# Performance work log

Measured on AMD Instinct MI355X. Metric: run time of the kernel, lower is better.

Reference implementation:

```python
import math
import jax
import jax.numpy as jnp
from jax import lax

D_MODEL = 1024
BATCH = 16
SEQ = 256
DEPTH = 4
DEC_BATCH = 8
DEC_SEQ = 2048
PAST_LEN = 512

GRID_W = 64
N_BRANCH = 4
BRANCH_W = D_MODEL // 4
HEAD_DIM = 64
Q_BLOCK = 128
NA_HEADS = BRANCH_W // HEAD_DIM
NA_WIN_R = 8
NA_WIN_C = 16
SWA_HEADS = BRANCH_W // HEAD_DIM
SWA_KV_HEADS = SWA_HEADS // 2
SWA_WINDOW = 128
SWA_BLOCK = 128
HY_WIDTH = BRANCH_W
HY_ORDER = 2
HY_FREQS = 16
HY_EMB = 1 + 2 * HY_FREQS
HY_HIDDEN = 64
HY_MIN_DECAY = 3.07
HY_MAX_DECAY = 15.35
DIFF_HD = 32
DIFF_HEADS = BRANCH_W // (2 * DIFF_HD)
D_FF = 128 * ((8 * D_MODEL // 3 + 127) // 128)
ROPE_BASE = 10000.0
EPS = 1e-6
NEG = -1e30
N_MOD = 9
NA_W = 3 * NA_HEADS * HEAD_DIM
SWA_QW = SWA_HEADS * HEAD_DIM
SWA_KVW = SWA_KV_HEADS * HEAD_DIM
SWA_W = SWA_QW + 2 * SWA_KVW
HY_IN_W = 3 * HY_WIDTH
DIFF_W = 3 * DIFF_HEADS * 2 * DIFF_HD
GATE_W = N_BRANCH * D_MODEL
SPLIT_IDX = (NA_W, NA_W + SWA_W, NA_W + SWA_W + HY_IN_W, NA_W + SWA_W + HY_IN_W + DIFF_W)
IN_W = SPLIT_IDX[-1] + GATE_W


F32 = jnp.float32


def rmsnorm(x, g):
    xf = x.astype(F32)
    y = xf * lax.rsqrt(jnp.mean(xf * xf, axis=-1, keepdims=True) + EPS)
    return (y * g.astype(F32)).astype(x.dtype)


def swiglu(h, w1, w3, w2):
    return (jax.nn.silu(h @ w1) * (h @ w3)) @ w2


def to_heads(t, n):
    B, L, _ = t.shape
    return t.reshape(B, L, n, -1).transpose(0, 2, 1, 3)


def from_heads(t):
    B, H, L, d = t.shape
    return t.transpose(0, 2, 1, 3).reshape(B, L, H * d)


def expand_kv(t):
    return jnp.repeat(t, SWA_HEADS // SWA_KV_HEADS, axis=1)


def rope_tables(L, dh):
    nf = dh // 4
    t = jnp.arange(L)
    freqs = ROPE_BASE ** (-jnp.arange(nf, dtype=F32) / nf)
    ang_r = (t // GRID_W).astype(F32)[:, None] * freqs
    ang_c = (t % GRID_W).astype(F32)[:, None] * freqs
    return (jnp.cos(ang_r), jnp.sin(ang_r), jnp.cos(ang_c), jnp.sin(ang_c))


def apply_rope(x, tabs):
    cr, sr, cc, sc = tabs
    nf = x.shape[-1] // 4
    xf = x.astype(F32)

    def rot(xa, cos, sin):
        a, b = xa[..., :nf], xa[..., nf:]
        return jnp.concatenate([a * cos - b * sin, b * cos + a * sin], axis=-1)

    half = 2 * nf
    out = jnp.concatenate([rot(xf[..., :half], cr, sr), rot(xf[..., half:], cc, sc)], axis=-1)
    return out.astype(x.dtype)


def rope_pair(x, tabs):
    return jnp.concatenate([apply_rope(x[..., :DIFF_HD], tabs), apply_rope(x[..., DIFF_HD:], tabs)], axis=-1)


def dense_attention(q, k, v, sink):
    B, H, Lq, d = q.shape
    nb = Lq // Q_BLOCK
    scale = d ** -0.5
    qb = jnp.moveaxis(q.reshape(B, H, nb, Q_BLOCK, d), 2, 0)

    def block(qi):
        s = jnp.einsum('bhqd,bhkd->bhqk', qi, k).astype(F32) * scale
        if sink is None:
            p = jax.nn.softmax(s, axis=-1)
        else:
            s_sink = jnp.broadcast_to(sink.astype(F32)[None, :, None, None], s.shape[:-1] + (1,))
            p = jax.nn.softmax(jnp.concatenate([s, s_sink], axis=-1), axis=-1)[..., :-1]
        return jnp.einsum('bhqk,bhkd->bhqd', p.astype(v.dtype), v)

    o = lax.map(block, qb)
    return jnp.moveaxis(o, 0, 2).reshape(B, H, Lq, v.shape[-1])


def diff_attention(q, k, v, lam):
    B, H, Lq, _ = q.shape
    Lk = k.shape[2]
    nb = Lq // Q_BLOCK
    scale = DIFF_HD ** -0.5
    qb = jnp.moveaxis(q.reshape(B, H, nb, Q_BLOCK, 2, DIFF_HD), 2, 0)
    kk = k.reshape(B, H, Lk, 2, DIFF_HD)

    def block(qi):
        s = jnp.einsum('bhqmd,bhkmd->bhmqk', qi, kk).astype(F32) * scale
        p = jax.nn.softmax(s, axis=-1)
        a = p[:, :, 0] - lam * p[:, :, 1]
        return jnp.einsum('bhqk,bhkd->bhqd', a.astype(v.dtype), v)

    o = lax.map(block, qb)
    return jnp.moveaxis(o, 0, 2).reshape(B, H, Lq, v.shape[-1])


def neighbourhood_attention(q, k, v, kc, vc, rpb):
    B, H, L, d = q.shape
    R = L // GRID_W
    kh = min(NA_WIN_R, R)
    scale = d ** -0.5
    qg = q.reshape(B, H, R, GRID_W, d)
    r = jnp.arange(R)
    rows = jnp.clip(r - kh // 2, 0, R - kh)[:, None] + jnp.arange(kh)[None, :]
    k_win = k.reshape(B, H, R, GRID_W, d)[:, :, rows]
    v_win = v.reshape(B, H, R, GRID_W, d)[:, :, rows]
    col = jnp.arange(GRID_W)
    c0 = jnp.clip(col - NA_WIN_C // 2, 0, GRID_W - NA_WIN_C)
    col_ok = (col[None, :] >= c0[:, None]) & (col[None, :] < c0[:, None] + NA_WIN_C)
    d_row = rows - r[:, None] + (NA_WIN_R - 1)
    d_col = jnp.clip(col[None, :] - col[:, None] + (NA_WIN_C - 1), 0, 2 * NA_WIN_C - 2)
    bias = rpb.astype(F32)[:, d_row[:, None, :, None], d_col[None, :, None, :]]
    s = jnp.einsum('bhrqd,bhrjkd->bhrqjk', qg, k_win).astype(F32) * scale + bias[None]
    s = jnp.where(col_ok[:, None, :], s, NEG).reshape(B, H, R, GRID_W, kh * GRID_W)
    s_ctx = jnp.einsum('bhrqd,bhcd->bhrqc', qg, kc).astype(F32) * scale
    p = jax.nn.softmax(jnp.concatenate([s, s_ctx], axis=-1), axis=-1).astype(v.dtype)
    nw = kh * GRID_W
    p_win = p[..., :nw].reshape(B, H, R, GRID_W, kh, GRID_W)
    o = jnp.einsum('bhrqjk,bhrjkd->bhrqd', p_win, v_win) + jnp.einsum('bhrqc,bhcd->bhrqd', p[..., nw:], vc)
    return o.reshape(B, H, L, d)


def window_attention(q, k, v, kc, vc, sink):
    B, H, L, d = q.shape
    nb = L // SWA_BLOCK
    scale = d ** -0.5
    pad = ((0, 0), (0, 0), (SWA_BLOCK, SWA_BLOCK), (0, 0))

    def band(t):
        tb = jnp.pad(t, pad).reshape(B, H, nb + 2, SWA_BLOCK, d)
        return jnp.concatenate([tb[:, :, :-2], tb[:, :, 1:-1], tb[:, :, 2:]], axis=3)

    k_b, v_b = band(k), band(v)
    qb = q.reshape(B, H, nb, SWA_BLOCK, d)
    q_pos = jnp.arange(nb)[:, None] * SWA_BLOCK + jnp.arange(SWA_BLOCK)[None, :]
    k_pos = jnp.arange(nb)[:, None] * SWA_BLOCK - SWA_BLOCK + jnp.arange(3 * SWA_BLOCK)[None, :]
    kp = k_pos[:, None, :]
    ok = (kp >= 0) & (kp < L) & (jnp.abs(kp - q_pos[:, :, None]) <= SWA_WINDOW)
    s = jnp.einsum('bhnqd,bhnkd->bhnqk', qb, k_b).astype(F32) * scale
    s = jnp.where(ok, s, NEG)
    s_ctx = jnp.einsum('bhnqd,bhcd->bhnqc', qb, kc).astype(F32) * scale
    s_sink = jnp.broadcast_to(sink.astype(F32)[None, :, None, None, None], (B, H, nb, SWA_BLOCK, 1))
    p = jax.nn.softmax(jnp.concatenate([s, s_ctx, s_sink], axis=-1), axis=-1).astype(v.dtype)
    nk = 3 * SWA_BLOCK
    Lc = kc.shape[2]
    o = jnp.einsum('bhnqk,bhnkd->bhnqd', p[..., :nk], v_b) + jnp.einsum('bhnqc,bhcd->bhnqd', p[..., nk:nk + Lc], vc)
    return o.reshape(B, H, L, d)


def hyena_filters(L, lp):
    tn = jnp.arange(L, dtype=F32) / L
    ang = 2.0 * math.pi * tn[:, None] * jnp.arange(1, HY_FREQS + 1, dtype=F32)[None, :]
    z = jnp.concatenate([tn[:, None], jnp.cos(ang), jnp.sin(ang)], axis=-1)
    w = lp['hy_sin_freq'].astype(F32)
    g = jnp.sin(w * (z @ lp['hy_w1'].astype(F32) + lp['hy_b1'].astype(F32)))
    g = jnp.sin(w * (g @ lp['hy_w2'].astype(F32) + lp['hy_b2'].astype(F32)))
    hfil = (g @ lp['hy_w3'].astype(F32)).reshape(L, HY_ORDER, 2, HY_WIDTH)
    rate = jnp.exp(lp['hy_log_decay'].astype(F32)).reshape(HY_ORDER, 2, HY_WIDTH)
    hfil = hfil * jnp.exp(-rate[None] * tn[:, None, None, None])
    full = jnp.concatenate([hfil[:, :, 0], jnp.zeros((1, HY_ORDER, HY_WIDTH), F32), hfil[1:, :, 1][::-1]], axis=0)
    return full / (jnp.sum(jnp.abs(full), axis=0, keepdims=True) + EPS)


def hyena(u, lp):
    B, L, _ = u.shape
    w = lp['hy_short_w']
    up = jnp.pad(u, ((0, 0), (1, 1), (0, 0)))
    z = up[:, :L] * w[0] + up[:, 1:L + 1] * w[1] + up[:, 2:] * w[2] + lp['hy_short_b']
    v, x1, x2 = jnp.split(z, 3, axis=-1)
    filt_f = jnp.fft.rfft(hyena_filters(L, lp), axis=0)
    y = v.astype(F32)
    for o, gate in enumerate((x1, x2)):
        yf = jnp.fft.rfft(y, n=2 * L, axis=1)
        conv = jnp.fft.irfft(yf * filt_f[None, :, o], n=2 * L, axis=1)[:, :L]
        y = gate.astype(F32) * (conv + lp['hy_skip'][o].astype(F32) * y)
    return y.astype(u.dtype)


def token_mixing(h, lp, l, ctx_cache):
    B, L, _ = h.shape
    proj = h @ lp['w_in']
    na_in, swa_in, hy_in, diff_in, gate_in = jnp.split(proj, list(SPLIT_IDX), axis=-1)
    na_q, na_k, na_v = [to_heads(t, NA_HEADS) for t in jnp.split(na_in, 3, axis=-1)]
    swa_q = to_heads(swa_in[..., :SWA_QW], SWA_HEADS)
    swa_k = to_heads(swa_in[..., SWA_QW:SWA_QW + SWA_KVW], SWA_KV_HEADS)
    swa_v = to_heads(swa_in[..., SWA_QW + SWA_KVW:], SWA_KV_HEADS)
    d_q, d_k, d_v = [to_heads(t, DIFF_HEADS) for t in jnp.split(diff_in, 3, axis=-1)]
    lam_init = 0.8 - 0.6 * math.exp(-0.3 * l)
    lvec = lp['diff_lambda'].astype(F32)
    lam = jnp.exp(jnp.sum(lvec[0] * lvec[1])) - jnp.exp(jnp.sum(lvec[2] * lvec[3])) + lam_init
    sink = lp['swa_sink']
    if ctx_cache is None:
        a_o = dense_attention(na_q, na_k, na_v, None)
        b_o = dense_attention(swa_q, expand_kv(swa_k), expand_kv(swa_v), sink)
        d_o = diff_attention(d_q, d_k, d_v, lam)
        ctx_out = (na_k, na_v, swa_k, swa_v, d_k, d_v)
    else:
        ck_na, cv_na, ck_swa, cv_swa, ck_d, cv_d = ctx_cache
# ... rest of the reference not shown
```

## Files before the change

kernel.hip:

```cpp
#include <hip/hip_runtime.h>
#include <hip/hip_cooperative_groups.h>
#include <cstdio>
#include <cstdint>
namespace cg = cooperative_groups;

#define LAS __attribute__((address_space(3)))
typedef unsigned short bf16_t;
typedef short bf16x8 __attribute__((ext_vector_type(8)));
typedef float f32x4 __attribute__((ext_vector_type(4)));
typedef float f32x2 __attribute__((ext_vector_type(2)));
typedef unsigned u32x4 __attribute__((ext_vector_type(4)));
typedef unsigned u32x2 __attribute__((ext_vector_type(2)));

constexpr int DM = 1024, DFF = 2816, INW = 6912, PROJW = 2816, GATEW = 4096;
constexpr int M_CTX = 4096, M_DEC = 16384, M_TOT = 20480;
constexpr int NLAYER = 4;
constexpr float EPSF = 1e-6f;
constexpr float LOG2E = 1.4426950408889634f;
constexpr size_t O_Y = 0, O_NAK = 20971520, O_NAV = 25165824, O_SWK = 29360128, O_SWV = 31457280, O_DFK = 33554432, O_DFV = 37748736;
enum { I_XP = 0, I_XS, I_CNAK, I_CNAV, I_CSWK, I_CSWV, I_CDFK, I_CDFV, I_C, I_CCTX, I_WADA, I_BADA, I_NF1, I_NMIX, I_NF2, I_FNORM,
       I_F1W1, I_F1W3, I_F1W2, I_F2W1, I_F2W3, I_F2W2, I_WIN, I_WBR, I_WOUT, I_RPB, I_SINK, I_HSW, I_HSB, I_HW1, I_HB1, I_HW2, I_HB2, I_HW3,
       I_HSF, I_HLD, I_HSKIP, I_DLAM, I_DSUB, N_IN };

constexpr size_t MiB = 1u << 20;
// ... 12 lines not shown
constexpr size_t WS_PROJ = 376 * MiB;
constexpr size_t WS_TR = 486 * MiB;
constexpr size_t WS_CK = 541 * MiB;
constexpr size_t WS_HFIL = 551 * MiB;
constexpr size_t WS_END = 560 * MiB;
constexpr int TRW = 1408;
constexpr size_t CK_NA = 0, CK_SW = 1048576, CK_DF = 1572864, CK_HALF = 2621440;
constexpr int LDS_BYTES = 147456;

struct Params { const float* in[N_IN]; float* out; unsigned char* ws; int ph_lo, ph_hi; };
struct Ctx { float* out; unsigned char* ws; };
constexpr size_t WS_TAB = 3 * MiB + 65536;
__device__ __forceinline__ const float* inp(const unsigned char* ws, int i) {
    const unsigned long long v = __hip_atomic_load((const unsigned long long*)(ws + WS_TAB) + i, __ATOMIC_RELAXED, __HIP_MEMORY_SCOPE_AGENT);
    const unsigned lo = __builtin_amdgcn_readfirstlane((unsigned)v), hi = __builtin_amdgcn_readfirstlane((unsigned)(v >> 32));
    return (const float*)(((unsigned long long)hi << 32) | lo);
}


__device__ __forceinline__ unsigned cvt_pk_bf16(float lo, float hi) { unsigned r; asm volatile("v_cvt_pk_bf16_f32 %0, %1, %2" : "=v"(r) : "v"(lo), "v"(hi)); return r; }
__device__ __forceinline__ float bf2f(unsigned short v) { return __uint_as_float(((unsigned)v) << 16); }
__device__ __forceinline__ float bflo(unsigned v) { return __uint_as_float(v << 16); }
__device__ __forceinline__ float bfhi(unsigned v) { return __uint_as_float(v & 0xffff0000u); }
__device__ __forceinline__ bf16_t f2bf1(float f) { return (bf16_t)(cvt_pk_bf16(f, 0.f) & 0xffffu); }
__device__ __forceinline__ float fast_exp2(float x) { return __builtin_amdgcn_exp2f(x); }
__device__ __forceinline__ float fast_rcp(float x) { return __builtin_amdgcn_rcpf(x); }
__device__ __forceinline__ float sigmoidf_(float x) { return fast_rcp(1.f + fast_exp2(-x * LOG2E)); }
__device__ __forceinline__ float wave_sum(float v) {
#pragma unroll
    for (int o = 1; o < 64; o <<= 1) v += __shfl_xor(v, o);
    return v;
// ... 460 lines not shown
        } else {
            const int base = pi < 320 ? 2048 : 2304, pj = pi < 320 ? pi - 192 : pi - 320, hh = pj >> 4, w = pj & 15, i = w & 7;
            const float f = fast_exp2(-(float)i * (13.287712379549449f / 8.f));
            a = base + hh * 32 + (w < 8 ? i : 16 + i); bofs = 8; ang = (w < 8 ? (float)gr : (float)gc) * f;
        }
        bf16_t* pa = PROJ + (size_t)(M_CTX + rowd) * PROJW + a;
        const float xa = bf2f(pa[0]), xb = bf2f(pa[bofs]);
        const float cs = __cosf(ang), sn = __sinf(ang);
        pa[0] = f2bf1(xa * cs - xb * sn); pa[bofs] = f2bf1(xb * cs + xa * sn);
    }
}

struct AttnState { float m, l; f32x4 o[4]; };
__device__ __forceinline__ f32x4 mfma16(bf16x8 a, bf16x8 b, f32x4 c) { return __builtin_amdgcn_mfma_f32_16x16x32_bf16(a, b, c, 0, 0, 0); }

struct Seg { const bf16_t* kb; const bf16_t* vt; int kstride, vstride, n; };
struct MaskP { const float* rp0; int qc, c0, kcol0, qt, ks0; };

template <int KS>
__device__ __forceinline__ void load_frags(const Seg& s0, const Seg& s1, int step, bf16x8 (&kf)[2 * KS], bf16x8 (&vf)[4]) {
    if (step < s0.n) {
        const bf16_t* kp = s0.kb + (size_t)step * s0.kstride; const bf16_t* vp = s0.vt + (size_t)step * s0.vstride;
#pragma unroll
        for (int ks = 0; ks < KS; ++ks) { kf[2 * ks] = *(const bf16x8*)(kp + ks * 32); kf[2 * ks + 1] = *(const bf16x8*)(kp + 4 * PROJW + ks * 32); }
#pragma unroll
        for (int nt = 0; nt < 4; ++nt) vf[nt] = *(const bf16x8*)(vp + (size_t)nt * 16 * M_TOT);
    } else {
        const int j = step - s0.n;
        const bf16_t* kp = s1.kb + (size_t)j * 2048; const bf16_t* vp = s1.vt + (size_t)j * 32;
#pragma unroll
        for (int ks = 0; ks < KS; ++ks) { kf[2 * ks] = *(const bf16x8*)(kp + ks * 32); kf[2 * ks + 1] = *(const bf16x8*)(kp + 4 * 64 + ks * 32); }
#pragma unroll
        for (int nt = 0; nt < 4; ++nt) vf[nt] = *(const bf16x8*)(vp + nt * 16 * 512);
    }
}

template <int KS, int MASK>
__device__ __forceinline__ void attn_step(AttnState& st, const bf16x8 (&qf)[KS], const bf16x8 (&kf)[2 * KS], const bf16x8 (&vf)[4], int step, int n0, float sc2, const MaskP& mp, int quad) {
    f32x4 a0 = (f32x4){0.f, 0.f, 0.f, 0.f}, a1 = a0;
#pragma unroll
    for (int ks = 0; ks < KS; ++ks) { a0 = mfma16(kf[2 * ks], qf[ks], a0); a1 = mfma16(kf[2 * ks + 1], qf[ks], a1); }
    float s2[8]; unsigned vm = 0xffu;
#pragma unroll
    for (int e = 0; e < 4; ++e) { s2[e] = a0[e]; s2[4 + e] = a1[e]; }
    if (MASK == 1 && step < n0) {
        const float* rp = mp.rp0 + step * 31; vm = 0u;
#pragma unroll
        for (int j = 0; j < 8; ++j) { const int kcol = mp.kcol0 + quad * 8 + j; const bool ok = (kcol >= mp.c0) && (kcol < mp.c0 + 16);
            const int dc = min(max(kcol - mp.qc + 15, 0), 30); s2[j] = (s2[j] * 0.125f + rp[dc]) * LOG2E; vm |= ok ? (1u << j) : 0u; }
    } else if (MASK == 2 && step < n0) {
        vm = 0u;
#pragma unroll
        for (int j = 0; j < 8; ++j) { const int dd = mp.ks0 + step * 32 + quad * 8 + j - mp.qt; const bool ok = (dd <= 128) && (dd >= -128); s2[j] *= sc2; vm |= ok ? (1u << j) : 0u; }
    } else {
#pragma unroll
        for (int j = 0; j < 8; ++j) s2[j] *= sc2;
    }
    float mx = -1e30f;
#pragma unroll
    for (int j = 0; j < 8; ++j) mx = fmaxf(mx, ((vm >> j) & 1u) ? s2[j] : -1e30f);
    mx = fmaxf(mx, __shfl_xor(mx, 16)); mx = fmaxf(mx, __shfl_xor(mx, 32));
    const float mn = fmaxf(st.m, mx), alpha = fast_exp2(st.m - mn);
    float pr[8]; float sum = 0.f;
#pragma unroll
    for (int j = 0; j < 8; ++j) { pr[j] = ((vm >> j) & 1u) ? fast_exp2(s2[j] - mn) : 0.f; sum += pr[j]; }
    sum += __shfl_xor(sum, 16); sum += __shfl_xor(sum, 32);
    st.l = st.l * alpha + sum; st.m = mn;
    u32x4 pw; pw.x = cvt_pk_bf16(pr[0], pr[1]); pw.y = cvt_pk_bf16(pr[2], pr[3]); pw.z = cvt_pk_bf16(pr[4], pr[5]); pw.w = cvt_pk_bf16(pr[6], pr[7]);
    const bf16x8 pf = __builtin_bit_cast(bf16x8, pw);
#pragma unroll
    for (int nt = 0; nt < 4; ++nt) st.o[nt] = mfma16(vf[nt], pf, st.o[nt] * alpha);
}

template <int KS, int MASK>
__device__ __forceinline__ void attn_run(AttnState& st, const bf16x8 (&qf)[KS], const Seg& s0, const Seg& s1, float sc2, const MaskP& mp, int l15, int quad) {
    const int ntot = s0.n + s1.n;
    bf16x8 ka[2 * KS], va[4], kb[2 * KS], vb[4];
    if (ntot > 0) load_frags<KS>(s0, s1, 0, ka, va);
    for (int s = 0; s < ntot; s += 2) {
        if (s + 1 < ntot) load_frags<KS>(s0, s1, s + 1, kb, vb);
        attn_step<KS, MASK>(st, qf, ka, va, s, s0.n, sc2, mp, quad);
        if (s + 1 < ntot) {
            if (s + 2 < ntot) load_frags<KS>(s0, s1, s + 2, ka, va);
            attn_step<KS, MASK>(st, qf, kb, vb, s + 1, s0.n, sc2, mp, quad);
        }
    }
}
__device__ __forceinline__ void st_init(AttnState& st, float m0, float l0) { st.m = m0; st.l = l0;
#pragma unroll
    for (int i = 0; i < 4; ++i) st.o[i] = (f32x4){0.f, 0.f, 0.f, 0.f}; }

__device__ __forceinline__ void attn_item(const Ctx& p, int l, int type, bool dec, int b, int h, int tile, int lane_) {
    const int lane = lane_, l15 = lane & 15, quad = lane >> 4;
    const bf16_t* PROJ = (const bf16_t*)(p.ws + WS_PROJ); const bf16_t* TR = (const bf16_t*)(p.ws + WS_TR);
    const bf16_t* CK = (const bf16_t*)(p.ws + WS_CK); const bf16_t* CV = CK + CK_HALF;
    bf16_t* BR = (bf16_t*)(p.ws + WS_BR);
    const int L = dec ? 2048 : 256, rowbase = dec ? M_CTX + b * 2048 : b * 256, q0 = tile * 16;
    const bf16_t* Pb = PROJ + (size_t)rowbase * PROJW;
    const size_t qrow = (size_t)(q0 + l15) * PROJW;
    MaskP mp; mp.rp0 = nullptr; mp.qc = 0; mp.c0 = 0; mp.kcol0 = 0; mp.qt = 0; mp.ks0 = 0;
    const int kr0 = (l15 >> 2) * 8 + (l15 & 3);
    const size_t klo0 = (size_t)kr0 * PROJW + quad * 8, vlo0 = (size_t)l15 * M_TOT + quad * 8; const int klo1 = kr0 * 64 + quad * 8, vlo1 = l15 * 512 + quad * 8;
    Seg s0, s1; s1.kb = nullptr; s1.vt = nullptr; s1.kstride = 2048; s1.vstride = 32; s1.n = dec ? 16 : 0;
    s0.kstride = 32 * PROJW; s0.vstride = 32;
    if (type == 0) {
        bf16x8 qf[2];
        qf[0] = *(const bf16x8*)(Pb + qrow + h * 64 + quad * 8); qf[1] = *(const bf16x8*)(Pb + qrow + h * 64 + 32 + quad * 8);
        const bf16_t* Kb = Pb + 256 + h * 64; const bf16_t* Vt = TR + (size_t)(h * 64) * M_TOT + rowbase;
        AttnState st; st_init(st, -1e30f, 0.f);
        const float sc2 = 0.125f * LOG2E;
        if (!dec) { s0.kb = Kb + klo0; s0.vt = Vt + vlo0; s0.n = 8; attn_run<2, 0>(st, qf, s0, s1, sc2, mp, l15, quad); }
        else {
            const int r = tile >> 2, cg4 = tile & 3, qc = cg4 * 16 + l15;
            const int c0 = min(max(qc - 8, 0), 48), rs = min(max(r - 4, 0), 24), kcol0 = cg4 == 0 ? 0 : (cg4 == 1 ? 8 : (cg4 == 2 ? 24 : 32));
            mp.rp0 = inp(p.ws, I_RPB) + ((size_t)(l * 4 + h)) * 15 * 31 + (rs - r + 7) * 31; mp.qc = qc; mp.c0 = c0; mp.kcol0 = kcol0;
            const int key0 = rs * 64 + kcol0;
            s0.kb = Kb + (size_t)key0 * PROJW + klo0; s0.vt = Vt + key0 + vlo0; s0.kstride = 64 * PROJW; s0.vstride = 64; s0.n = 8;
            s1.kb = CK + CK_NA + (size_t)(b * 4 + h) * 512 * 64 + klo1; s1.vt = CV + CK_NA + (size_t)(b * 4 + h) * 64 * 512 + vlo1;
            attn_run<2, 1>(st, qf, s0, s1, sc2, mp, l15, quad);
        }
        const float il = fast_rcp(st.l);
        bf16_t* o = BR + (size_t)(rowbase + q0 + l15) * 256 + h * 64 + quad * 4;
#pragma unroll
        for (int nt = 0; nt < 4; ++nt) { u32x2 w; w.x = cvt_pk_bf16(st.o[nt][0] * il, st.o[nt][1] * il); w.y = cvt_pk_bf16(st.o[nt][2] * il, st.o[nt][3] * il); *(u32x2*)(o + nt * 16) = w; }
    } else if (type == 1) {
        const int kvh = h >> 1;
        bf16x8 qf[2];
        qf[0] = *(const bf16x8*)(Pb + qrow + 768 + h * 64 + quad * 8); qf[1] = *(const bf16x8*)(Pb + qrow + 768 + h * 64 + 32 + quad * 8);
        const bf16_t* Kb = Pb + 1024 + kvh * 64; const bf16_t* Vt = TR + (size_t)(256 + kvh * 64) * M_TOT + rowbase;
        const float sink = inp(p.ws, I_SINK)[l * 4 + h];
        AttnState st; st_init(st, sink * LOG2E, 1.f);
        const float sc2 = 0.125f * LOG2E;
        if (!dec) { s0.kb = Kb + klo0; s0.vt = Vt + vlo0; s0.n = 8; attn_run<2, 0>(st, qf, s0, s1, sc2, mp, l15, quad); }
        else {
            const int sfirst = (q0 - 128) & ~31, kbeg = max(sfirst, 0), kend = min(sfirst + 288, L);
            mp.qt = q0 + l15; mp.ks0 = kbeg;
            s0.kb = Kb + (size_t)kbeg * PROJW + klo0; s0.vt = Vt + kbeg + vlo0; s0.n = (kend - kbeg) >> 5;
            s1.kb = CK + CK_SW + (size_t)(b * 2 + kvh) * 512 * 64 + klo1; s1.vt = CV + CK_SW + (size_t)(b * 2 + kvh) * 64 * 512 + vlo1;
            attn_run<2, 2>(st, qf, s0, s1, sc2, mp, l15, quad);
        }
        const float il = fast_rcp(st.l);
        bf16_t* o = BR + (size_t)M_TOT * 256 + (size_t)(rowbase + q0 + l15) * 256 + h * 64 + quad * 4;
#pragma unroll
        for (int nt = 0; nt < 4; ++nt) { u32x2 w; w.x = cvt_pk_bf16(st.o[nt][0] * il, st.o[nt][1] * il); w.y = cvt_pk_bf16(st.o[nt][2] * il, st.o[nt][3] * il); *(u32x2*)(o + nt * 16) = w; }
    } else {
        const bf16_t* Vt = TR + (size_t)(384 + h * 64) * M_TOT + rowbase;
        const float sc2 = 0.17677669529663687f * LOG2E;
        f32x4 o0[4]; float l0 = 1.f;
        s0.vt = Vt + vlo0; s0.n = L >> 5;
        s1.vt = CV + CK_DF + (size_t)(b * 4 + h) * 64 * 512 + vlo1;
#pragma unroll 1
        for (int mpi = 0; mpi < 2; ++mpi) {
            bf16x8 qf[1]; qf[0] = *(const bf16x8*)(Pb + qrow + 2048 + h * 64 + mpi * 32 + quad * 8);
            AttnState st; st_init(st, -1e30f, 0.f);
            s0.kb = Pb + 2304 + h * 64 + mpi * 32 + klo0; s1.kb = CK + CK_DF + (size_t)(b * 4 + h) * 512 * 64 + mpi * 32 + klo1;
            attn_run<1, 0>(st, qf, s0, s1, sc2, mp, l15, quad);
            if (mpi == 0) { l0 = st.l;
#pragma unroll
                for (int i = 0; i < 4; ++i) o0[i] = st.o[i]; }
            else {
                const float lam = ((const float*)(p.ws + WS_LAM))[l], lam_init = 0.8f - 0.6f * __expf(-0.3f * (float)l);
                const float i0 = fast_rcp(l0), i1 = lam * fast_rcp(st.l);
                f32x4 d[4]; float ss = 0.f;
#pragma unroll
                for (int i = 0; i < 4; ++i) { d[i] = o0[i] * i0 - st.o[i] * i1; ss += (d[i][0] * d[i][0] + d[i][1] * d[i][1]) + (d[i][2] * d[i][2] + d[i][3] * d[i][3]); }
                ss += __shfl_xor(ss, 16); ss += __shfl_xor(ss, 32);
                const float rs = rsqrtf(ss * (1.f / 64.f) + EPSF) * (1.f - lam_init);
                const float* sg = inp(p.ws, I_DSUB) + l * 64 + quad * 4;
                bf16_t* o = BR + (size_t)3 * M_TOT * 256 + (size_t)(rowbase + q0 + l15) * 256 + h * 64 + quad * 4;
#pragma unroll
                for (int nt = 0; nt < 4; ++nt) { const f32x4 g4 = *(const f32x4*)(sg + nt * 16); const f32x4 v = d[nt] * rs * g4;
                    u32x2 w; w.x = cvt_pk_bf16(v[0], v[1]); w.y = cvt_pk_bf16(v[2], v[3]); *(u32x2*)(o + nt * 16) = w; }
            }
        }
    }
}

__device__ __forceinline__ void hyena_unit(const Ctx& p, LAS unsigned char* lds, int l, int c, bool dec) {
    const int tid = opaque_tid(), lane = tid & 63, wave = __builtin_amdgcn_readfirstlane(tid >> 6), l15 = lane & 15, quad = lane >> 4;
    const int L = dec ? 2048 : 256, B = dec ? 8 : 16, LP = L + 8, rowbase = dec ? M_CTX : 0, L2 = 2 * L;
    LAS bf16_t* COP = (LAS bf16_t*)lds;
    LAS bf16_t* YA = (LAS bf16_t*)(lds + 65536);
    LAS bf16_t* YB = (LAS bf16_t*)(lds + 65536 + 33024);
    LAS float* RED = (LAS float*)(lds + 65536 + 2 * 33024);
    const bf16_t* TR = (const bf16_t*)(p.ws + WS_TR);
    bf16_t* BR2 = (bf16_t*)(p.ws + WS_BR) + (size_t)2 * M_TOT * 256;
    const float* HF = (const float*)(p.ws + WS_HFIL) + (dec ? 262144 : 0);
    { const bf16_t* src = TR + (size_t)(640 + c) * M_TOT + rowbase;
      for (int i = tid; i < B * L / 8; i += 512) { const int e = i * 8, b = e / L, t = e - b * L; *(LAS u32x4*)(YA + b * LP + t) = *(const u32x4*)(src + e); } }
// ... 49 lines not shown
                    r[0] = bflo(gw.x) * (cv[0] + skip * bflo(yw.x)); r[1] = bfhi(gw.x) * (cv[1] + skip * bfhi(yw.x));
                    r[2] = bflo(gw.y) * (cv[2] + skip * bflo(yw.y)); r[3] = bfhi(gw.y) * (cv[3] + skip * bfhi(yw.y));
                    if (o == 0) { u32x2 w; w.x = cvt_pk_bf16(r[0], r[1]); w.y = cvt_pk_bf16(r[2], r[3]); *(LAS u32x2*)(YB + l15 * LP + t) = w; }
                    else { bf16_t* op = BR2 + (size_t)(rowbase + l15 * L + t) * 256 + c;
                        op[0] = f2bf1(r[0]); op[256] = f2bf1(r[1]); op[512] = f2bf1(r[2]); op[768] = f2bf1(r[3]); }
                }
            }
        }
    }
    __syncthreads();
}

__device__ __forceinline__ void mix_phase(const Ctx& p, LAS unsigned char* lds, int l) {
    const int G = gridDim.x;
    for (int u = blockIdx.x; u < 512; u += G) hyena_unit(p, lds, l, u & 255, u < 256);
    const int tid_ = opaque_tid(), wave = tid_ >> 6, gw = blockIdx.x * 8 + wave, NGW = G * 8;
    for (int it = gw; it < 15360; it += NGW) {
        int type, r; bool dec;
        if (it < 12288) { dec = true; const int k = it >> 12; type = 2 - k; r = it & 4095; const int tile = r & 127, bh = r >> 7; attn_item(p, l, type, dec, bh >> 2, bh & 3, tile, tid_ & 63); }
        else { dec = false; const int q = it - 12288, k = q >> 10; type = 2 - k; r = q & 1023; const int tile = r & 15, bh = r >> 4; attn_item(p, l, type, dec, bh >> 2, bh & 3, tile, tid_ & 63); }
    }
}


#define XB_TMO      128
#define XB_XCNT(j)  (256  + 64 * (j))
#define XB_XSUB(j)  (1280 + 64 * (j))
#define XB_XGEN(j)  (2304 + 64 * (j))
#define XB_TOP      3328
#define XB_TOPGEN   3392
#define XB_SPIN_CAP (1u << 22)
__device__ __forceinline__ unsigned xb_ld(unsigned* p)              { return __hip_atomic_load(p, __ATOMIC_RELAXED, __HIP_MEMORY_SCOPE_AGENT); }
__device__ __forceinline__ unsigned xb_add(unsigned* p, unsigned v) { return __hip_atomic_fetch_add(p, v, __ATOMIC_RELAXED, __HIP_MEMORY_SCOPE_AGENT); }
__device__ __forceinline__ unsigned xb_xcc_id() { return (unsigned)__builtin_amdgcn_s_getreg((3 << 11) | 20) & 0xFu; }
#define XB_SPIN(cond, bar) do { unsigned _sp = 0; while (cond) { __builtin_amdgcn_s_sleep(1); \
    if ((++_sp & 255u) == 0u) { if (xb_ld(&(bar)[XB_TMO])) break; if (_sp > XB_SPIN_CAP) { atomicAdd(&(bar)[XB_TMO], 1u); break; } } } } while (0)
struct XcdBarrier { unsigned* bar; unsigned x; volatile LAS unsigned* st; };
__device__ __forceinline__ XcdBarrier xcd_barrier_post(unsigned* bar, volatile LAS unsigned* st) {
// ... 41 lines not shown
        }
    }
    __syncthreads();
}

__global__ void __launch_bounds__(512, 2) mega(Params P) {
    extern __shared__ __attribute__((aligned(16))) unsigned char lds_raw[];
    LAS unsigned char* lds = (LAS unsigned char*)lds_raw;
    cg::grid_group grid = cg::this_grid();
    volatile LAS unsigned* MISC = (volatile LAS unsigned*)(lds + LDS_BYTES - 64);
    if (threadIdx.x < 16) MISC[threadIdx.x] = 0u;
    __syncthreads();
    (void)xcd_barrier_post((unsigned*)(P.ws + WS_CTL) + 1024, MISC);
#pragma unroll 1
    for (int ph = P.ph_lo; ph < P.ph_hi; ++ph) {
        Ctx p; p.ws = P.ws; p.out = P.out; asm volatile("" : "+s"(p.ws), "+s"(p.out));
        unsigned char* ws = p.ws;
        if (ph == 0) {
            if (threadIdx.x < N_IN) { ((unsigned long long*)(ws + WS_TAB))[threadIdx.x] = (unsigned long long)P.in[threadIdx.x]; }
            asm volatile("s_waitcnt vmcnt(0)" ::: "memory"); __syncthreads();
#ifndef NO_PREP
            prep_mod(p, lds); __syncthreads(); prep_layer(p, lds, 0);
#endif
        }
        else if (ph == 49) final_norm_phase(p);
        else {
            const int l = (ph - 1) / 12, s = (ph - 1) % 12;
            const bool is_gemm = (s == 1 || s == 2 || s == 4 || s == 7 || s == 8 || s == 10 || s == 11);
            if (is_gemm) {
                pg8::Gemm g; pg8::Sched S; pg8::Epi E; bool perm;
                S.G = gridDim.x; S.c = blockIdx.x; S.mode = 0; S.nM = M_TOT / 256;
// ... 57 lines not shown
```

Before: 10.19 ms.

## Restructure attention as 128-query workgroup blocks sharing LDS-staged K/V tiles

Replaces per-wave 16-query attention items, where each wave streamed its own K/V fragments from global memory, with 128-query workgroup blocks. All eight waves share 64-key K/V tiles that are double-buffered in LDS with a swizzled layout and skip masked sub-tiles. Differential attention now computes both softmax maps in a single pass over K/V instead of two, and work items are remapped so consecutive blocks land on the same XCD. Pointers are also cast to the global address space so the compiler can emit global rather than flat loads. The cost is per-tile workgroup barriers and wasted loads for the sparse neighbourhood windows.

```diff
diff --git a/kernel.hip b/kernel.hip
--- a/kernel.hip
+++ b/kernel.hip
@@ -5,6 +5,7 @@
 namespace cg = cooperative_groups;
 
 #define LAS __attribute__((address_space(3)))
+#define GAS __attribute__((address_space(1)))
 typedef unsigned short bf16_t;
 typedef short bf16x8 __attribute__((ext_vector_type(8)));
 typedef float f32x4 __attribute__((ext_vector_type(4)));
@@ -50,7 +51,7 @@
 __device__ __forceinline__ const float* inp(const unsigned char* ws, int i) {
     const unsigned long long v = __hip_atomic_load((const unsigned long long*)(ws + WS_TAB) + i, __ATOMIC_RELAXED, __HIP_MEMORY_SCOPE_AGENT);
     const unsigned lo = __builtin_amdgcn_readfirstlane((unsigned)v), hi = __builtin_amdgcn_readfirstlane((unsigned)(v >> 32));
-    return (const float*)(((unsigned long long)hi << 32) | lo);
+    return (const float*)(const GAS float*)(((unsigned long long)hi << 32) | lo);
 }
 
 
@@ -541,165 +542,151 @@
 struct AttnState { float m, l; f32x4 o[4]; };
 __device__ __forceinline__ f32x4 mfma16(bf16x8 a, bf16x8 b, f32x4 c) { return __builtin_amdgcn_mfma_f32_16x16x32_bf16(a, b, c, 0, 0, 0); }
 
-struct Seg { const bf16_t* kb; const bf16_t* vt; int kstride, vstride, n; };
-struct MaskP { const float* rp0; int qc, c0, kcol0, qt, ks0; };
-
-template <int KS>
-__device__ __forceinline__ void load_frags(const Seg& s0, const Seg& s1, int step, bf16x8 (&kf)[2 * KS], bf16x8 (&vf)[4]) {
-    if (step < s0.n) {
-        const bf16_t* kp = s0.kb + (size_t)step * s0.kstride; const bf16_t* vp = s0.vt + (size_t)step * s0.vstride;
-#pragma unroll
-        for (int ks = 0; ks < KS; ++ks) { kf[2 * ks] = *(const bf16x8*)(kp + ks * 32); kf[2 * ks + 1] = *(const bf16x8*)(kp + 4 * PROJW + ks * 32); }
-#pragma unroll
-        for (int nt = 0; nt < 4; ++nt) vf[nt] = *(const bf16x8*)(vp + (size_t)nt * 16 * M_TOT);
-    } else {
-        const int j = step - s0.n;
-        const bf16_t* kp = s1.kb + (size_t)j * 2048; const bf16_t* vp = s1.vt + (size_t)j * 32;
-#pragma unroll
-        for (int ks = 0; ks < KS; ++ks) { kf[2 * ks] = *(const bf16x8*)(kp + ks * 32); kf[2 * ks + 1] = *(const bf16x8*)(kp + 4 * 64 + ks * 32); }
-#pragma unroll
-        for (int nt = 0; nt < 4; ++nt) vf[nt] = *(const bf16x8*)(vp + nt * 16 * 512);
-    }
-}
-
-template <int KS, int MASK>
-__device__ __forceinline__ void attn_step(AttnState& st, const bf16x8 (&qf)[KS], const bf16x8 (&kf)[2 * KS], const bf16x8 (&vf)[4], int step, int n0, float sc2, const MaskP& mp, int quad) {
-    f32x4 a0 = (f32x4){0.f, 0.f, 0.f, 0.f}, a1 = a0;
-#pragma unroll
-    for (int ks = 0; ks < KS; ++ks) { a0 = mfma16(kf[2 * ks], qf[ks], a0); a1 = mfma16(kf[2 * ks + 1], qf[ks], a1); }
-    float s2[8]; unsigned vm = 0xffu;
-#pragma unroll
-    for (int e = 0; e < 4; ++e) { s2[e] = a0[e]; s2[4 + e] = a1[e]; }
-    if (MASK == 1 && step < n0) {
-        const float* rp = mp.rp0 + step * 31; vm = 0u;
-#pragma unroll
-        for (int j = 0; j < 8; ++j) { const int kcol = mp.kcol0 + quad * 8 + j; const bool ok = (kcol >= mp.c0) && (kcol < mp.c0 + 16);
-            const int dc = min(max(kcol - mp.qc + 15, 0), 30); s2[j] = (s2[j] * 0.125f + rp[dc]) * LOG2E; vm |= ok ? (1u << j) : 0u; }
-    } else if (MASK == 2 && step < n0) {
-        vm = 0u;
-#pragma unroll
-        for (int j = 0; j < 8; ++j) { const int dd = mp.ks0 + step * 32 + quad * 8 + j - mp.qt; const bool ok = (dd <= 128) && (dd >= -128); s2[j] *= sc2; vm |= ok ? (1u << j) : 0u; }
-    } else {
-#pragma unroll
-        for (int j = 0; j < 8; ++j) s2[j] *= sc2;
-    }
+__device__ __forceinline__ bf16x8 softmax_p(AttnState& st, const float (&s2)[8], unsigned vm, float& alpha) {
     float mx = -1e30f;
 #pragma unroll
     for (int j = 0; j < 8; ++j) mx = fmaxf(mx, ((vm >> j) & 1u) ? s2[j] : -1e30f);
     mx = fmaxf(mx, __shfl_xor(mx, 16)); mx = fmaxf(mx, __shfl_xor(mx, 32));
-    const float mn = fmaxf(st.m, mx), alpha = fast_exp2(st.m - mn);
+    const float mn = fmaxf(st.m, mx); alpha = fast_exp2(st.m - mn);
     float pr[8]; float sum = 0.f;
 #pragma unroll
     for (int j = 0; j < 8; ++j) { pr[j] = ((vm >> j) & 1u) ? fast_exp2(s2[j] - mn) : 0.f; sum += pr[j]; }
     sum += __shfl_xor(sum, 16); sum += __shfl_xor(sum, 32);
     st.l = st.l * alpha + sum; st.m = mn;
     u32x4 pw; pw.x = cvt_pk_bf16(pr[0], pr[1]); pw.y = cvt_pk_bf16(pr[2], pr[3]); pw.z = cvt_pk_bf16(pr[4], pr[5]); pw.w = cvt_pk_bf16(pr[6], pr[7]);
-    const bf16x8 pf = __builtin_bit_cast(bf16x8, pw);
-#pragma unroll
-    for (int nt = 0; nt < 4; ++nt) st.o[nt] = mfma16(vf[nt], pf, st.o[nt] * alpha);
-}
-
-template <int KS, int MASK>
-__device__ __forceinline__ void attn_run(AttnState& st, const bf16x8 (&qf)[KS], const Seg& s0, const Seg& s1, float sc2, const MaskP& mp, int l15, int quad) {
-    const int ntot = s0.n + s1.n;
-    bf16x8 ka[2 * KS], va[4], kb[2 * KS], vb[4];
-    if (ntot > 0) load_frags<KS>(s0, s1, 0, ka, va);
-    for (int s = 0; s < ntot; s += 2) {
-        if (s + 1 < ntot) load_frags<KS>(s0, s1, s + 1, kb, vb);
-        attn_step<KS, MASK>(st, qf, ka, va, s, s0.n, sc2, mp, quad);
-        if (s + 1 < ntot) {
-            if (s + 2 < ntot) load_frags<KS>(s0, s1, s + 2, ka, va);
-            attn_step<KS, MASK>(st, qf, kb, vb, s + 1, s0.n, sc2, mp, quad);
-        }
-    }
+    return __builtin_bit_cast(bf16x8, pw);
 }
 __device__ __forceinline__ void st_init(AttnState& st, float m0, float l0) { st.m = m0; st.l = l0;
 #pragma unroll
     for (int i = 0; i < 4; ++i) st.o[i] = (f32x4){0.f, 0.f, 0.f, 0.f}; }
 
-__device__ __forceinline__ void attn_item(const Ctx& p, int l, int type, bool dec, int b, int h, int tile, int lane_) {
-    const int lane = lane_, l15 = lane & 15, quad = lane >> 4;
+constexpr int AT_ROWB = 144;
+constexpr int AT_TILEB = 64 * AT_ROWB;
+template <int TYPE>
+__device__ __forceinline__ void attn_block(const Ctx& p, LAS unsigned char* lds, int l, bool dec, int b, int h, int qblk) {
+    const int tid = opaque_tid(), lane = tid & 63, wave = __builtin_amdgcn_readfirstlane(tid >> 6), l15 = lane & 15, quad = lane >> 4;
     const bf16_t* PROJ = (const bf16_t*)(p.ws + WS_PROJ); const bf16_t* TR = (const bf16_t*)(p.ws + WS_TR);
     const bf16_t* CK = (const bf16_t*)(p.ws + WS_CK); const bf16_t* CV = CK + CK_HALF;
     bf16_t* BR = (bf16_t*)(p.ws + WS_BR);
-    const int L = dec ? 2048 : 256, rowbase = dec ? M_CTX + b * 2048 : b * 256, q0 = tile * 16;
+    const int L = dec ? 2048 : 256, rowbase = dec ? M_CTX + b * 2048 : b * 256, q0 = qblk * 128 + wave * 16;
     const bf16_t* Pb = PROJ + (size_t)rowbase * PROJW;
     const size_t qrow = (size_t)(q0 + l15) * PROJW;
-    MaskP mp; mp.rp0 = nullptr; mp.qc = 0; mp.c0 = 0; mp.kcol0 = 0; mp.qt = 0; mp.ks0 = 0;
+    LAS unsigned char* KL = lds; LAS unsigned char* VL = lds + 2 * AT_TILEB;
+    int qcol, kcol, vcol, hk, Hc; size_t ckoff;
+    if (TYPE == 0) { qcol = h * 64; kcol = 256 + h * 64; vcol = h * 64; hk = h; Hc = 4; ckoff = CK_NA; }
+    else if (TYPE == 1) { qcol = 768 + h * 64; kcol = 1024 + (h >> 1) * 64; vcol = 256 + (h >> 1) * 64; hk = h >> 1; Hc = 2; ckoff = CK_SW; }
+    else { qcol = 2048 + h * 64; kcol = 2304 + h * 64; vcol = 384 + h * 64; hk = h; Hc = 4; ckoff = CK_DF; }
+    int lat0, nlat; const int ncache = dec ? 8 : 0;
+    int rs_w = 0, r_w = 0, cg4 = 0;
+    if (!dec) { lat0 = 0; nlat = 4; }
+    else if (TYPE == 0) { const int r0 = qblk * 2; const int rsA = min(max(r0 - 4, 0), 24), rsB = min(max(r0 - 3, 0), 24); lat0 = rsA; nlat = rsB + 8 - rsA;
+        r_w = r0 + (wave >> 2); rs_w = min(max(r_w - 4, 0), 24); cg4 = wave & 3; }
+    else if (TYPE == 1) { const int q0b = qblk * 128; lat0 = max(q0b - 128, 0) >> 6; nlat = (min(q0b + 256, L) >> 6) - lat0; }
+    else { lat0 = 0; nlat = 32; }
+    const int ntile = nlat + ncache;
+    const int srow = tid >> 3, sch = tid & 7;
+    const int kst_off = srow * AT_ROWB + ((sch ^ (((srow >> 4) & 1) << 2)) << 4), vst_off = srow * AT_ROWB + (sch << 4);
+    const bf16_t* klat = Pb + kcol + (size_t)srow * PROJW + sch * 8;
+    const bf16_t* vlat = TR + (size_t)(vcol + srow) * M_TOT + rowbase + sch * 8;
+    const bf16_t* kcac = CK + ckoff + ((size_t)(b * Hc + hk) * 512 + srow) * 64 + sch * 8;
+    const bf16_t* vcac = CV + ckoff + ((size_t)(b * Hc + hk) * 64 + srow) * 512 + sch * 8;
     const int kr0 = (l15 >> 2) * 8 + (l15 & 3);
-    const size_t klo0 = (size_t)kr0 * PROJW + quad * 8, vlo0 = (size_t)l15 * M_TOT + quad * 8; const int klo1 = kr0 * 64 + quad * 8, vlo1 = l15 * 512 + quad * 8;
-    Seg s0, s1; s1.kb = nullptr; s1.vt = nullptr; s1.kstride = 2048; s1.vstride = 32; s1.n = dec ? 16 : 0;
-    s0.kstride = 32 * PROJW; s0.vstride = 32;
-    if (type == 0) {
-        bf16x8 qf[2];
-        qf[0] = *(const bf16x8*)(Pb + qrow + h * 64 + quad * 8); qf[1] = *(const bf16x8*)(Pb + qrow + h * 64 + 32 + quad * 8);
-        const bf16_t* Kb = Pb + 256 + h * 64; const bf16_t* Vt = TR + (size_t)(h * 64) * M_TOT + rowbase;
-        AttnState st; st_init(st, -1e30f, 0.f);
-        const float sc2 = 0.125f * LOG2E;
-        if (!dec) { s0.kb = Kb + klo0; s0.vt = Vt + vlo0; s0.n = 8; attn_run<2, 0>(st, qf, s0, s1, sc2, mp, l15, quad); }
-        else {
-            const int r = tile >> 2, cg4 = tile & 3, qc = cg4 * 16 + l15;
-            const int c0 = min(max(qc - 8, 0), 48), rs = min(max(r - 4, 0), 24), kcol0 = cg4 == 0 ? 0 : (cg4 == 1 ? 8 : (cg4 == 2 ? 24 : 32));
-            mp.rp0 = inp(p.ws, I_RPB) + ((size_t)(l * 4 + h)) * 15 * 31 + (rs - r + 7) * 31; mp.qc = qc; mp.c0 = c0; mp.kcol0 = kcol0;
-            const int key0 = rs * 64 + kcol0;
-            s0.kb = Kb + (size_t)key0 * PROJW + klo0; s0.vt = Vt + key0 + vlo0; s0.kstride = 64 * PROJW; s0.vstride = 64; s0.n = 8;
-            s1.kb = CK + CK_NA + (size_t)(b * 4 + h) * 512 * 64 + klo1; s1.vt = CV + CK_NA + (size_t)(b * 4 + h) * 64 * 512 + vlo1;
-            attn_run<2, 1>(st, qf, s0, s1, sc2, mp, l15, quad);
-        }
-        const float il = fast_rcp(st.l);
-        bf16_t* o = BR + (size_t)(rowbase + q0 + l15) * 256 + h * 64 + quad * 4;
-#pragma unroll
-        for (int nt = 0; nt < 4; ++nt) { u32x2 w; w.x = cvt_pk_bf16(st.o[nt][0] * il, st.o[nt][1] * il); w.y = cvt_pk_bf16(st.o[nt][2] * il, st.o[nt][3] * il); *(u32x2*)(o + nt * 16) = w; }
-    } else if (type == 1) {
-        const int kvh = h >> 1;
-        bf16x8 qf[2];
-        qf[0] = *(const bf16x8*)(Pb + qrow + 768 + h * 64 + quad * 8); qf[1] = *(const bf16x8*)(Pb + qrow + 768 + h * 64 + 32 + quad * 8);
-        const bf16_t* Kb = Pb + 1024 + kvh * 64; const bf16_t* Vt = TR + (size_t)(256 + kvh * 64) * M_TOT + rowbase;
-        const float sink = inp(p.ws, I_SINK)[l * 4 + h];
-        AttnState st; st_init(st, sink * LOG2E, 1.f);
-        const float sc2 = 0.125f * LOG2E;
-        if (!dec) { s0.kb = Kb + klo0; s0.vt = Vt + vlo0; s0.n = 8; attn_run<2, 0>(st, qf, s0, s1, sc2, mp, l15, quad); }
-        else {
-            const int sfirst = (q0 - 128) & ~31, kbeg = max(sfirst, 0), kend = min(sfirst + 288, L);
-            mp.qt = q0 + l15; mp.ks0 = kbeg;
-            s0.kb = Kb + (size_t)kbeg * PROJW + klo0; s0.vt = Vt + kbeg + vlo0; s0.n = (kend - kbeg) >> 5;
-            s1.kb = CK + CK_SW + (size_t)(b * 2 + kvh) * 512 * 64 + klo1; s1.vt = CV + CK_SW + (size_t)(b * 2 + kvh) * 64 * 512 + vlo1;
-            attn_run<2, 2>(st, qf, s0, s1, sc2, mp, l15, quad);
-        }
-        const float il = fast_rcp(st.l);
-        bf16_t* o = BR + (size_t)M_TOT * 256 + (size_t)(rowbase + q0 + l15) * 256 + h * 64 + quad * 4;
-#pragma unroll
-        for (int nt = 0; nt < 4; ++nt) { u32x2 w; w.x = cvt_pk_bf16(st.o[nt][0] * il, st.o[nt][1] * il); w.y = cvt_pk_bf16(st.o[nt][2] * il, st.o[nt][3] * il); *(u32x2*)(o + nt * 16) = w; }
+    bf16x8 qf[2];
+    qf[0] = *(const bf16x8*)(Pb + qrow + qcol + quad * 8); qf[1] = *(const bf16x8*)(Pb + qrow + qcol + 32 + quad * 8);
+    AttnState sa, sb;
+    float sc2;
+    if (TYPE == 1) { st_init(sa, inp(p.ws, I_SINK)[l * 4 + h] * LOG2E, 1.f); sc2 = 0.125f * LOG2E; }
+    else if (TYPE == 0) { st_init(sa, -1e30f, 0.f); sc2 = 0.125f * LOG2E; }
+    else { st_init(sa, -1e30f, 0.f); sc2 = 0.17677669529663687f * LOG2E; }
+    st_init(sb, -1e30f, 0.f);
+    const float* rpb = inp(p.ws, I_RPB) + ((size_t)(l * 4 + h)) * 15 * 31;
+    const int qc = cg4 * 16 + l15, c0 = min(max(qc - 8, 0), 48), qt = q0 + l15;
+    u32x4 kreg, vreg;
+    { const bool lat = 0 < nlat; const bf16_t* ks = lat ? klat + (size_t)lat0 * 64 * PROJW : kcac; const bf16_t* vs = lat ? vlat + lat0 * 64 : vcac;
+      kreg = *(const u32x4*)ks; vreg = *(const u32x4*)vs; }
+    *(LAS u32x4*)(KL + kst_off) = kreg; *(LAS u32x4*)(VL + vst_off) = vreg;
+    __syncthreads();
+#pragma unroll 1
+    for (int i = 0; i < ntile; ++i) {
+        const int buf = i & 1;
+        if (i + 1 < ntile) { const int n = i + 1; const bool lat = n < nlat; const int j = n - nlat;
+            const bf16_t* ks = lat ? klat + (size_t)(lat0 + n) * 64 * PROJW : kcac + (size_t)j * 4096; const bf16_t* vs = lat ? vlat + (lat0 + n) * 64 : vcac + j * 64;
+            kreg = *(const u32x4*)ks; vreg = *(const u32x4*)vs; }
+        const bool masked = dec && (i < nlat) && (TYPE != 2);
+        bool tile_on = true;
+        if (TYPE == 0 && masked) { const int krow = lat0 + i; tile_on = (krow >= rs_w) && (krow < rs_w + 8); }
+        if (tile_on) {
+            const LAS unsigned char* kt = KL + buf * AT_TILEB; const LAS unsigned char* vt = VL + buf * AT_TILEB;
+#pragma unroll
+            for (int ss = 0; ss < 2; ++ss) {
+                bool on = true;
+                if (TYPE == 0 && masked) on = !((cg4 == 0 && ss == 1) || (cg4 == 3 && ss == 0));
+                if (TYPE == 1 && masked) { const int k0 = (lat0 + i) * 64 + ss * 32; on = (k0 + 31 >= q0 - 128) && (k0 <= q0 + 15 + 128); }
+                if (on) {
+                    const int krA = ss * 32 + kr0, krB = krA + 4;
+                    const int swA = ((krA >> 4) & 1) << 2, swB = ((krB >> 4) & 1) << 2;
+                    bf16x8 kf[2][2];
+#pragma unroll
+                    for (int c = 0; c < 2; ++c) { kf[0][c] = *(const LAS bf16x8*)(kt + krA * AT_ROWB + (((c * 4 + quad) ^ swA) << 4)); kf[1][c] = *(const LAS bf16x8*)(kt + krB * AT_ROWB + (((c * 4 + quad) ^ swB) << 4)); }
+                    bf16x8 vf[4];
+#pragma unroll
+                    for (int nt = 0; nt < 4; ++nt) vf[nt] = *(const LAS bf16x8*)(vt + (nt * 16 + l15) * AT_ROWB + ss * 64 + (quad << 4));
+                    const f32x4 z4 = (f32x4){0.f, 0.f, 0.f, 0.f};
+                    if (TYPE == 2) {
+                        const f32x4 a0 = mfma16(kf[0][0], qf[0], z4), a1 = mfma16(kf[1][0], qf[0], z4), b0 = mfma16(kf[0][1], qf[1], z4), b1 = mfma16(kf[1][1], qf[1], z4);
+                        float s2[8], t2[8];
+#pragma unroll
+                        for (int e = 0; e < 4; ++e) { s2[e] = a0[e] * sc2; s2[4 + e] = a1[e] * sc2; t2[e] = b0[e] * sc2; t2[4 + e] = b1[e] * sc2; }
+                        float alA, alB; const bf16x8 pA = softmax_p(sa, s2, 0xffu, alA); const bf16x8 pB = softmax_p(sb, t2, 0xffu, alB);
+#pragma unroll
+                        for (int nt = 0; nt < 4; ++nt) { sa.o[nt] = mfma16(vf[nt], pA, sa.o[nt] * alA); sb.o[nt] = mfma16(vf[nt], pB, sb.o[nt] * alB); }
+                    } else {
+                        f32x4 a0 = mfma16(kf[0][0], qf[0], z4), a1 = mfma16(kf[1][0], qf[0], z4); a0 = mfma16(kf[0][1], qf[1], a0); a1 = mfma16(kf[1][1], qf[1], a1);
+                        float s2[8]; unsigned vm = 0xffu;
+#pragma unroll
+                        for (int e = 0; e < 4; ++e) { s2[e] = a0[e]; s2[4 + e] = a1[e]; }
+                        if (TYPE == 0 && masked) {
+                            const float* rp = rpb + (lat0 + i - r_w + 7) * 31; vm = 0u;
+#pragma unroll
+                            for (int j = 0; j < 8; ++j) { const int kc = ss * 32 + quad * 8 + j; const bool ok = (kc >= c0) && (kc < c0 + 16);
+                                const int dc = min(max(kc - qc + 15, 0), 30); s2[j] = (s2[j] * 0.125f + rp[dc]) * LOG2E; vm |= ok ? (1u << j) : 0u; }
+                        } else if (TYPE == 1 && masked) {
+                            vm = 0u;
+#pragma unroll
+                            for (int j = 0; j < 8; ++j) { const int dd = (lat0 + i) * 64 + ss * 32 + quad * 8 + j - qt; const bool ok = (dd <= 128) && (dd >= -128); s2[j] *= sc2; vm |= ok ? (1u << j) : 0u; }
+                        } else {
+#pragma unroll
+                            for (int j = 0; j < 8; ++j) s2[j] *= sc2;
+                        }
+                        float al; const bf16x8 pA = softmax_p(sa, s2, vm, al);
+#pragma unroll
+                        for (int nt = 0; nt < 4; ++nt) sa.o[nt] = mfma16(vf[nt], pA, sa.o[nt] * al);
+                    }
+                }
+            }
+        }
+        if (i + 1 < ntile) { const int nb = (i + 1) & 1; *(LAS u32x4*)(KL + nb * AT_TILEB + kst_off) = kreg; *(LAS u32x4*)(VL + nb * AT_TILEB + vst_off) = vreg; }
+        __syncthreads();
+    }
+    const size_t orow = (size_t)(rowbase + q0 + l15) * 256 + h * 64 + quad * 4;
+    if (TYPE != 2) {
+        const float il = fast_rcp(sa.l);
+        bf16_t* o = BR + (TYPE == 1 ? (size_t)M_TOT * 256 : 0) + orow;
+#pragma unroll
+        for (int nt = 0; nt < 4; ++nt) { u32x2 w; w.x = cvt_pk_bf16(sa.o[nt][0] * il, sa.o[nt][1] * il); w.y = cvt_pk_bf16(sa.o[nt][2] * il, sa.o[nt][3] * il); *(u32x2*)(o + nt * 16) = w; }
     } else {
-        const bf16_t* Vt = TR + (size_t)(384 + h * 64) * M_TOT + rowbase;
-        const float sc2 = 0.17677669529663687f * LOG2E;
-        f32x4 o0[4]; float l0 = 1.f;
-        s0.vt = Vt + vlo0; s0.n = L >> 5;
-        s1.vt = CV + CK_DF + (size_t)(b * 4 + h) * 64 * 512 + vlo1;
-#pragma unroll 1
-        for (int mpi = 0; mpi < 2; ++mpi) {
-            bf16x8 qf[1]; qf[0] = *(const bf16x8*)(Pb + qrow + 2048 + h * 64 + mpi * 32 + quad * 8);
-            AttnState st; st_init(st, -1e30f, 0.f);
-            s0.kb = Pb + 2304 + h * 64 + mpi * 32 + klo0; s1.kb = CK + CK_DF + (size_t)(b * 4 + h) * 512 * 64 + mpi * 32 + klo1;
-            attn_run<1, 0>(st, qf, s0, s1, sc2, mp, l15, quad);
-            if (mpi == 0) { l0 = st.l;
-#pragma unroll
-                for (int i = 0; i < 4; ++i) o0[i] = st.o[i]; }
-            else {
-                const float lam = ((const float*)(p.ws + WS_LAM))[l], lam_init = 0.8f - 0.6f * __expf(-0.3f * (float)l);
-                const float i0 = fast_rcp(l0), i1 = lam * fast_rcp(st.l);
-                f32x4 d[4]; float ss = 0.f;
-#pragma unroll
-                for (int i = 0; i < 4; ++i) { d[i] = o0[i] * i0 - st.o[i] * i1; ss += (d[i][0] * d[i][0] + d[i][1] * d[i][1]) + (d[i][2] * d[i][2] + d[i][3] * d[i][3]); }
-                ss += __shfl_xor(ss, 16); ss += __shfl_xor(ss, 32);
-                const float rs = rsqrtf(ss * (1.f / 64.f) + EPSF) * (1.f - lam_init);
-                const float* sg = inp(p.ws, I_DSUB) + l * 64 + quad * 4;
-                bf16_t* o = BR + (size_t)3 * M_TOT * 256 + (size_t)(rowbase + q0 + l15) * 256 + h * 64 + quad * 4;
-#pragma unroll
-                for (int nt = 0; nt < 4; ++nt) { const f32x4 g4 = *(const f32x4*)(sg + nt * 16); const f32x4 v = d[nt] * rs * g4;
-                    u32x2 w; w.x = cvt_pk_bf16(v[0], v[1]); w.y = cvt_pk_bf16(v[2], v[3]); *(u32x2*)(o + nt * 16) = w; }
-            }
-        }
+        const float lam = ((const float*)(p.ws + WS_LAM))[l], lam_init = 0.8f - 0.6f * __expf(-0.3f * (float)l);
+        const float i0 = fast_rcp(sa.l), i1 = lam * fast_rcp(sb.l);
+        f32x4 d[4]; float ss = 0.f;
+#pragma unroll
+        for (int i = 0; i < 4; ++i) { d[i] = sa.o[i] * i0 - sb.o[i] * i1; ss += (d[i][0] * d[i][0] + d[i][1] * d[i][1]) + (d[i][2] * d[i][2] + d[i][3] * d[i][3]); }
+        ss += __shfl_xor(ss, 16); ss += __shfl_xor(ss, 32);
+        const float rs = rsqrtf(ss * (1.f / 64.f) + EPSF) * (1.f - lam_init);
+        const float* sg = inp(p.ws, I_DSUB) + l * 64 + quad * 4;
+        bf16_t* o = BR + (size_t)3 * M_TOT * 256 + orow;
+#pragma unroll
+        for (int nt = 0; nt < 4; ++nt) { const f32x4 g4 = *(const f32x4*)(sg + nt * 16); const f32x4 v = d[nt] * rs * g4;
+            u32x2 w; w.x = cvt_pk_bf16(v[0], v[1]); w.y = cvt_pk_bf16(v[2], v[3]); *(u32x2*)(o + nt * 16) = w; }
     }
 }
 
@@ -779,14 +766,18 @@
 __device__ __forceinline__ void mix_phase(const Ctx& p, LAS unsigned char* lds, int l) {
     const int G = gridDim.x;
     for (int u = blockIdx.x; u < 512; u += G) hyena_unit(p, lds, l, u & 255, u < 256);
-    const int tid_ = opaque_tid(), wave = tid_ >> 6, gw = blockIdx.x * 8 + wave, NGW = G * 8;
-    for (int it = gw; it < 15360; it += NGW) {
-        int type, r; bool dec;
-        if (it < 12288) { dec = true; const int k = it >> 12; type = 2 - k; r = it & 4095; const int tile = r & 127, bh = r >> 7; attn_item(p, l, type, dec, bh >> 2, bh & 3, tile, tid_ & 63); }
-        else { dec = false; const int q = it - 12288, k = q >> 10; type = 2 - k; r = q & 1023; const int tile = r & 15, bh = r >> 4; attn_item(p, l, type, dec, bh >> 2, bh & 3, tile, tid_ & 63); }
-    }
-}
-
+#ifdef PROBE_HY2
+    for (int u = blockIdx.x; u < 512; u += G) hyena_unit(p, lds, l, u & 255, u < 256);
+#endif
+    const int vcu = (G % 8 == 0) ? ((int)blockIdx.x % 8) * (G / 8) + (int)blockIdx.x / 8 : (int)blockIdx.x;
+#pragma unroll 1
+    for (int it = vcu; it < 1920; it += G) {
+        if (it < 1536) { const int k = it >> 9, r = it & 511, qblk = r & 15, bh = r >> 4;
+            if (k == 0) attn_block<2>(p, lds, l, true, bh >> 2, bh & 3, qblk); else if (k == 1) attn_block<1>(p, lds, l, true, bh >> 2, bh & 3, qblk); else attn_block<0>(p, lds, l, true, bh >> 2, bh & 3, qblk); }
+        else { const int q = it - 1536, k = q >> 7, r = q & 127, qblk = r & 1, bh = r >> 1;
+            if (k == 0) attn_block<2>(p, lds, l, false, bh >> 2, bh & 3, qblk); else if (k == 1) attn_block<1>(p, lds, l, false, bh >> 2, bh & 3, qblk); else attn_block<0>(p, lds, l, false, bh >> 2, bh & 3, qblk); }
+    }
+}
 
 #define XB_TMO      128
 #define XB_XCNT(j)  (256  + 64 * (j))
@@ -858,7 +849,8 @@
     (void)xcd_barrier_post((unsigned*)(P.ws + WS_CTL) + 1024, MISC);
 #pragma unroll 1
     for (int ph = P.ph_lo; ph < P.ph_hi; ++ph) {
-        Ctx p; p.ws = P.ws; p.out = P.out; asm volatile("" : "+s"(p.ws), "+s"(p.out));
+        GAS unsigned char* ws_g = (GAS unsigned char*)P.ws; GAS float* out_g = (GAS float*)P.out; asm volatile("" : "+s"(ws_g), "+s"(out_g));
+        Ctx p; p.ws = (unsigned char*)ws_g; p.out = (float*)out_g;
         unsigned char* ws = p.ws;
         if (ph == 0) {
             if (threadIdx.x < N_IN) { ((unsigned long long*)(ws + WS_TAB))[threadIdx.x] = (unsigned long long)P.in[threadIdx.x]; }
```

Measured after the change: 8.506 ms. -16.5%, faster.
